# Kernel optimization log

Measured on AMD Instinct MI355X. Metric: run time of the kernel, lower is better.

Reference implementation:

```python
import jax, jax.numpy as jnp
from jax import lax

D_MODEL = 2048
BATCH = 1
SEQ = 8192
DEPTH = 2

GRID_W = 64
CTX_LEN = 256
HEAD_DIM = 128
N_BRANCH = 4
BRANCH_W = D_MODEL // N_BRANCH
A_HEADS = BRANCH_W // HEAD_DIM
A_KV_HEADS = A_HEADS // 2
KV_W = A_KV_HEADS * HEAD_DIM
ROPE_THETA = 10000.0
ROPE_HALF = HEAD_DIM // 4
Q_BLOCK = 128
B_GROUPS = 4
B_GROUP_W = BRANCH_W // B_GROUPS
POOL_WINDOWS = (2, 4, 8, 16)
C_GROUPS = 4
C_GROUP_W = BRANCH_W // C_GROUPS
C_CHUNK = 128
D_HEADS = BRANCH_W // HEAD_DIM
NA_WIN_H = 8
NA_WIN_W = 16
FFN_HIDDEN = -(-(8 * D_MODEL) // (3 * 256)) * 256
EPS = 1e-6

A_Q0 = 0
A_K0 = A_Q0 + A_HEADS * HEAD_DIM
A_V0 = A_K0 + KV_W
A_END = A_V0 + KV_W
B0 = A_END
B_END = B0 + BRANCH_W
C_U0 = B_END
C_V0 = C_U0 + BRANCH_W
C_END = C_V0 + BRANCH_W
D_Q0 = C_END
D_K0 = D_Q0 + D_HEADS * HEAD_DIM
D_V0 = D_K0 + D_HEADS * HEAD_DIM
D_END = D_V0 + D_HEADS * HEAD_DIM
G0 = D_END
IN_COLS = G0 + N_BRANCH * D_MODEL


def _rms(x, g):
    xf = x.astype(jnp.float32)
    y = xf * lax.rsqrt(jnp.mean(xf * xf, axis=-1, keepdims=True) + EPS)
    return (y * g.astype(jnp.float32)).astype(x.dtype)


def _layernorm(x, g, b):
    xf = x.astype(jnp.float32)
    mu = jnp.mean(xf, axis=-1, keepdims=True)
    var = jnp.mean(jnp.square(xf - mu), axis=-1, keepdims=True)
    y = (xf - mu) * lax.rsqrt(var + EPS) * g.astype(jnp.float32) + b.astype(jnp.float32)
    return y.astype(x.dtype)


def _modulate(h, shift, scale):
    return h * (1.0 + scale) + shift


def _heads(a):
    return a.reshape(a.shape[:-1] + (-1, HEAD_DIM))


def _rope_tables(n):
    t = jnp.arange(n)
    row = (t // GRID_W).astype(jnp.float32)
    col = (t % GRID_W).astype(jnp.float32)
    inv = ROPE_THETA ** (-jnp.arange(ROPE_HALF, dtype=jnp.float32) / ROPE_HALF)
    ang = jnp.concatenate([row[:, None] * inv, col[:, None] * inv], axis=-1)
    return jnp.cos(ang), jnp.sin(ang)


def _apply_rope(x, cos, sin):
    b, n, h, d = x.shape
    xr = x.reshape(b, n, h, 2, 2, ROPE_HALF)
    x1, x2 = xr[..., 0, :], xr[..., 1, :]
    cs = cos.reshape(n, 2, ROPE_HALF)[None, :, None].astype(x.dtype)
    sn = sin.reshape(n, 2, ROPE_HALF)[None, :, None].astype(x.dtype)
    return jnp.stack([x1 * cs - x2 * sn, x2 * cs + x1 * sn], axis=-2).reshape(b, n, h, d)


def _block_attention(q, k, v):
    b, n, h, d = q.shape
    hkv = k.shape[2]
    g = h // hkv
    qb = q.reshape(b, n // Q_BLOCK, Q_BLOCK, hkv, g, d).transpose(1, 0, 2, 3, 4, 5)
    scale = d ** -0.5

    def one(qblk):
        s = jnp.einsum('bqkgd,bskd->bkgqs', qblk, k).astype(jnp.float32) * scale
        p = jax.nn.softmax(s, axis=-1).astype(v.dtype)
        return jnp.einsum('bkgqs,bskd->bqkgd', p, v)

    o = lax.map(one, qb)
    return o.transpose(1, 0, 2, 3, 4, 5).reshape(b, n, h * d)


def _pool_mix(p, w, scale):
    b, n, _ = p.shape
    pg = p.reshape(b, n, B_GROUPS, B_GROUP_W).astype(jnp.float32)
    cs = jnp.concatenate([jnp.zeros_like(pg[:, :1]), jnp.cumsum(pg, axis=1)], axis=1)
    t = jnp.arange(n)[:, None]
    half = jnp.array(POOL_WINDOWS, jnp.int32)[None, :] // 2
    lo = jnp.clip(t - half, 0, n)
    hi = jnp.clip(t + half, 0, n)
    gidx = jnp.arange(B_GROUPS)[None, :]
    win = cs[:, hi, gidx] - cs[:, lo, gidx]
    mean = win / (hi - lo).astype(jnp.float32)[None, :, :, None]
    dlt = (mean - pg).astype(p.dtype)
    y = jnp.einsum('bngc,gce->bnge', dlt, w).reshape(b, n, BRANCH_W)
    return y * scale


def _chunk_mlp(u, v, g, bn, ws, bs):
    b, n, _ = v.shape
    vn = _layernorm(v, g, bn).reshape(b, n // C_CHUNK, C_CHUNK, C_GROUPS, C_GROUP_W)
    mixed = jnp.einsum('gpq,bkqgc->bkpgc', ws, vn) + bs.T[None, None, :, :, None]
    return u * mixed.reshape(b, n, BRANCH_W)


def _neighbourhood_attention(q, k, v, k_ctx, v_ctx, rpb, rows):
    b, n, h, d = q.shape
    wh = min(NA_WIN_H, rows)
    qg = q.reshape(b, rows, GRID_W, h, d)
    kg = k.reshape(b, rows, GRID_W, h, d)
    vg = v.reshape(b, rows, GRID_W, h, d)
    r = jnp.arange(rows)
    r0 = jnp.clip(r - wh // 2, 0, rows - wh)
    dr_idx = r0[:, None] + jnp.arange(wh)[None, :] - r[:, None] + (NA_WIN_H - 1)
    cc = jnp.arange(GRID_W)
    c0 = jnp.clip(cc - NA_WIN_W // 2, 0, GRID_W - NA_WIN_W)
    col_idx = c0[:, None] + jnp.arange(NA_WIN_W)[None, :]
    dc_idx = col_idx - cc[:, None] + (NA_WIN_W - 1)
    rpb_cols = rpb[:, :, dc_idx]
    scale = d ** -0.5
    n_loc = wh * NA_WIN_W

    def one_row(args):
        q_row, start, dr = args
        k_rows = lax.dynamic_slice_in_dim(kg, start, wh, axis=1)
        v_rows = lax.dynamic_slice_in_dim(vg, start, wh, axis=1)
        k_win = k_rows[:, :, col_idx]
        v_win = v_rows[:, :, col_idx]
        bias = rpb_cols[:, dr].transpose(0, 2, 1, 3).astype(jnp.float32)
        s_loc = jnp.einsum('bchd,bicjhd->bhcij', q_row, k_win).astype(jnp.float32) * scale + bias
        s_ctx = jnp.einsum('bchd,blhd->bhcl', q_row, k_ctx).astype(jnp.float32) * scale
        s = jnp.concatenate([s_loc.reshape(b, h, GRID_W, n_loc), s_ctx], axis=-1)
        p = jax.nn.softmax(s, axis=-1).astype(v.dtype)
        p_loc = p[..., :n_loc].reshape(b, h, GRID_W, wh, NA_WIN_W)
        p_ctx = p[..., n_loc:]
        return (jnp.einsum('bhcij,bicjhd->bchd', p_loc, v_win)
                + jnp.einsum('bhcl,blhd->bchd', p_ctx, v_ctx))

    o = lax.map(one_row, (qg.transpose(1, 0, 2, 3, 4), r0, dr_idx))
    return o.transpose(1, 0, 2, 3, 4).reshape(b, n, h * d)


def _merge(outs, gate_logits, w_br, w_o):
    y = jnp.einsum('bnik,ikd->bnid', outs, w_br)
    gates = jax.nn.sigmoid(gate_logits.reshape(y.shape))
    return jnp.sum(gates * y, axis=2) @ w_o


def _swiglu(h, wg, wu, wd):
    return (jax.nn.silu(h @ wg) * (h @ wu)) @ wd


def setup_inputs(seed: int = 0) -> dict:
    key = jax.random.key(seed)
    ks = jax.random.split(key, 25)
    L, D = DEPTH, D_MODEL

    def nrm(k, shape, s):
        return jax.random.normal(k, shape, jnp.float32) * s

    def gain(k, shape):
        return 1.0 + 0.02 * jax.random.normal(k, shape, jnp.float32)

    return {
        'x': nrm(ks[0], (BATCH, SEQ, D), 1.0),
        'c': nrm(ks[1], (BATCH, D), 1.0),
        'ctx': nrm(ks[2], (BATCH, CTX_LEN, D), 1.0),
        'c_ctx': nrm(ks[3], (D,), 1.0),
        'ada_w': nrm(ks[4], (L, D, 6 * D), 0.5 * D ** -0.5),
        'ada_b': nrm(ks[5], (L, 6 * D), 0.01),
        'norm_pre_mix': gain(ks[6], (L, D)),
        'norm_post_mix': gain(ks[7], (L, D)),
        'norm_pre_ffn': gain(ks[8], (L, D)),
        'norm_post_ffn': gain(ks[9], (L, D)),
        'w_in': nrm(ks[10], (L, D, IN_COLS), D ** -0.5),
        'a_q_norm': gain(ks[11], (L, HEAD_DIM)),
        'a_k_norm': gain(ks[12], (L, HEAD_DIM)),
        'b_w': nrm(ks[13], (L, B_GROUPS, B_GROUP_W, B_GROUP_W), B_GROUP_W ** -0.5),
        'b_scale': gain(ks[14], (L, BRANCH_W)),
        'c_norm_g': gain(ks[15], (L, BRANCH_W)),
        'c_norm_b': nrm(ks[16], (L, BRANCH_W), 0.02),
        'c_ws': nrm(ks[17], (L, C_GROUPS, C_CHUNK, C_CHUNK), C_CHUNK ** -0.5),
        'c_bs': gain(ks[18], (L, C_GROUPS, C_CHUNK)),
        'd_rpb': nrm(ks[19], (L, D_HEADS, 2 * NA_WIN_H - 1, 2 * NA_WIN_W - 1), 0.1),
        'w_br': nrm(ks[20], (L, N_BRANCH, BRANCH_W, D), BRANCH_W ** -0.5),
        'w_o': nrm(ks[21], (L, D, D), D ** -0.5),
        'w_gate': nrm(ks[22], (L, D, FFN_HIDDEN), D ** -0.5),
        'w_up': nrm(ks[23], (L, D, FFN_HIDDEN), D ** -0.5),
        'w_down': nrm(ks[24], (L, FFN_HIDDEN, D), FFN_HIDDEN ** -0.5),
    }


def reference(x, c, ctx, c_ctx, ada_w, ada_b, norm_pre_mix, norm_post_mix, norm_pre_ffn,
              norm_post_ffn, w_in, a_q_norm, a_k_norm, b_w, b_scale, c_norm_g, c_norm_b,
              c_ws, c_bs, d_rpb, w_br, w_o, w_gate, w_up, w_down):
    n = x.shape[1]
    rows = n // GRID_W
    cos, sin = _rope_tables(n)
    xl, xc = x, ctx
    for layer in range(DEPTH):
        last = layer == DEPTH - 1
        w = w_in[layer]
        mod_l = (jax.nn.silu(c) @ ada_w[layer] + ada_b[layer])[:, None, :]
        mod_c = (jax.nn.silu(c_ctx) @ ada_w[layer] + ada_b[layer])[None, None, :]
        sh_l, sc_l, g_l, shf_l, scf_l, gf_l = jnp.split(mod_l, 6, axis=-1)
        sh_c, sc_c, g_c, shf_c, scf_c, gf_c = jnp.split(mod_c, 6, axis=-1)

        hl = _modulate(_rms(xl, norm_pre_mix[layer]), sh_l, sc_l)
        hc = _modulate(_rms(xc, norm_pre_mix[layer]), sh_c, sc_c)

        if last:
            pc_a = hc @ w[:, A_K0:A_END]
            pc_d = hc @ w[:, D_K0:D_END]
        else:
            pc = hc @ w
            pc_a = pc[..., A_K0:A_END]
            pc_d = pc[..., D_K0:D_END]
        ka_c = _rms(_heads(pc_a[..., :KV_W]), a_k_norm[layer])
        va_c = _heads(pc_a[..., KV_W:])
        kd_c = _heads(pc_d[..., :BRANCH_W])
        vd_c = _heads(pc_d[..., BRANCH_W:])

        pl = hl @ w
        qa = _apply_rope(_rms(_heads(pl[..., A_Q0:A_K0]), a_q_norm[layer]), cos, sin)
        ka = _apply_rope(_rms(_heads(pl[..., A_K0:A_V0]), a_k_norm[layer]), cos, sin)
        va = _heads(pl[..., A_V0:A_END])
# ... rest of the reference not shown
```

## Files before the change

### kernel.hip

```cpp
#include <hip/hip_runtime.h>
#include <hip/hip_cooperative_groups.h>
#include <cstdio>
#include <cstdint>
namespace cg = cooperative_groups;

#ifndef MK_COOP
#define MK_COOP 1
#endif

typedef unsigned short bf16_t;
typedef short bf16x8 __attribute__((ext_vector_type(8)));
typedef float f32x4 __attribute__((ext_vector_type(4)));
typedef unsigned u32x4 __attribute__((ext_vector_type(4)));
typedef unsigned u32x2 __attribute__((ext_vector_type(2)));

constexpr int DM = 2048, SEQ = 8192, CTXL = 256, MR = SEQ + CTXL, NIN = 12288, FF = 5632, HD = 128, GW = 64;
constexpr int A_Q0 = 0, A_K0 = 512, A_V0 = 768, B0 = 1024, C_U0 = 1536, C_V0 = 2048, D_Q0 = 2560, D_K0 = 3072, D_V0 = 3584, G0 = 4096;
constexpr float EPS = 1e-6f;
constexpr int NTHR = 512, NWAVE = 8;
constexpr int LDS_BYTES = 147456;

enum { I_X = 0, I_C, I_CTX, I_CCTX, I_ADAW, I_ADAB, I_NPRE_MIX, I_NPOST_MIX, I_NPRE_FFN, I_NPOST_FFN, I_WIN, I_AQN, I_AKN, I_BW, I_BSCALE,
       I_CNG, I_CNB, I_CWS, I_CBS, I_RPB, I_WBR, I_WO, I_WG, I_WU, I_WD, N_IN };

constexpr size_t MiB = 1u << 20;
constexpr size_t WS_CTL = 0, CTL_BYTES = 1 * MiB;
constexpr size_t CTL_MOD = 256 * 1024;
constexpr size_t WS_W = 2 * MiB, WPL = 131 * MiB;
constexpr size_t W_IN = 0, W_BR = 48 * MiB, W_O = 56 * MiB, W_GU = 64 * MiB, W_D = 108 * MiB, W_B = 130 * MiB;
constexpr size_t WS_X = 264 * MiB;
constexpr size_t WS_XN = 330 * MiB;
constexpr size_t WS_PL = 363 * MiB;
constexpr size_t WS_H = WS_PL;
constexpr size_t WS_OUTS = 561 * MiB;
constexpr size_t WS_DLT = 594 * MiB;
constexpr size_t WS_MRG = 603 * MiB;
constexpr size_t WS_MRGB = 669 * MiB;
constexpr size_t WS_END = 702 * MiB;

struct Args { const float* in[N_IN]; float* out; unsigned char* ws; int ph_lo, ph_hi; };

__device__ __forceinline__ unsigned f2bf(float f) { unsigned u = __builtin_bit_cast(unsigned, f); return (u + 0x7fffu + ((u >> 16) & 1u)) >> 16; }
__device__ __forceinline__ unsigned pk2(float lo, float hi) { return f2bf(lo) | (f2bf(hi) << 16); }
__device__ __forceinline__ float bflo(unsigned w) { return __builtin_bit_cast(float, w << 16); }
__device__ __forceinline__ float bfhi(unsigned w) { return __builtin_bit_cast(float, w & 0xffff0000u); }
__device__ __forceinline__ float bf2f(bf16_t h) { return __builtin_bit_cast(float, (unsigned)h << 16); }
__device__ __forceinline__ float wave_sum(float v) {
#pragma unroll
    for (int o = 32; o >= 1; o >>= 1) v += __shfl_xor(v, o);
    return v;
}
__device__ __forceinline__ int otid() { int t = threadIdx.x; asm volatile("" : "+v"(t)); return t; }
__device__ __forceinline__ float sigmoidf_(float x) { return __builtin_amdgcn_rcpf(1.f + __expf(-x)); }
__device__ __forceinline__ float siluf_(float x) { return x * __builtin_amdgcn_rcpf(1.f + __expf(-x)); }

struct Unit { int pm, pn; };
struct Gemm { const bf16_t* A; const bf16_t* Bt; int lda, ldb, K; };
constexpr int NXCD = 8, WGM = 8;
struct StaticOrder {
    int nM, nN, nwg, G, c;
    __device__ void init(int M, int N, int G_, int c_) { nM = M / 256; nN = N / 256; nwg = nM * nN; G = G_; c = c_; }
    __device__ bool next(int i, Unit& u) const {
        const long L = (long)i * G + c; if (L >= nwg) return false;
        int wgid = (int)L; { const int q = nwg / NXCD, r = nwg % NXCD, xcd = wgid % NXCD, off = wgid / NXCD; wgid = (xcd < r ? xcd * (q + 1) : r * (q + 1) + (xcd - r) * q) + off; }
        const int nig = WGM * nN, gid = wgid / nig, fm = gid * WGM, gsz = (nM - fm) < WGM ? (nM - fm) : WGM;
        u.pm = fm + ((wgid % nig) % gsz); u.pn = (wgid % nig) / gsz; return true;
    }
    __device__ __forceinline__ void a_ready(const Unit&) const {}
    __device__ __forceinline__ void done(const Unit&) const {}
};
struct MergeOrder {
    StaticOrder base;
    __device__ bool next(int i, Unit& u) const { Unit t; if (!base.next(i >> 2, t)) return false; const int pass = i & 3; u.pm = pass * 33 + t.pm; u.pn = pass * 8 + t.pn; return true; }
    __device__ __forceinline__ void a_ready(const Unit&) const {}
    __device__ __forceinline__ void done(const Unit&) const {}
};

struct EpiIn {
    static constexpr bool PERM = true, AFTER_DRAIN = false, KHOOK = false;
    bf16_t* PL;
    __device__ __forceinline__ void operator()(const f32x4 (&acc)[2][2][4][2], const Unit& u, int wr, int wc, int fr, int fq) const {
        const bool gate = u.pn >= (G0 / 256);
#pragma unroll
        for (int ai = 0; ai < 2; ++ai)
#pragma unroll
            for (int m = 0; m < 4; ++m) {
                const int row = u.pm * 256 + ai * 128 + wr * 64 + m * 16 + fr;
#pragma unroll
                for (int bj = 0; bj < 2; ++bj) {
                    const int col = u.pn * 256 + bj * 128 + wc * 32 + 8 * fq;
                    f32x4 v0 = acc[ai][bj][m][0], v1 = acc[ai][bj][m][1];
                    if (gate) {
#pragma unroll
                        for (int e = 0; e < 4; ++e) { v0[e] = sigmoidf_(v0[e]); v1[e] = sigmoidf_(v1[e]); }
                    }
                    u32x4 w; w.x = pk2(v0[0], v0[1]); w.y = pk2(v0[2], v0[3]); w.z = pk2(v1[0], v1[1]); w.w = pk2(v1[2], v1[3]);
                    *(u32x4*)(PL + (size_t)row * NIN + col) = w;
                }
            }
    }
};
struct EpiScale {
    static constexpr bool PERM = true, AFTER_DRAIN = false, KHOOK = false;
    bf16_t* O; int ldc; const float* scale;
    __device__ __forceinline__ void operator()(const f32x4 (&acc)[2][2][4][2], const Unit& u, int wr, int wc, int fr, int fq) const {
#pragma unroll
        for (int bj = 0; bj < 2; ++bj) {
            const int col = u.pn * 256 + bj * 128 + wc * 32 + 8 * fq;
            const f32x4 s0 = *(const f32x4*)(scale + col), s1 = *(const f32x4*)(scale + col + 4);
#pragma unroll
            for (int ai = 0; ai < 2; ++ai)
#pragma unroll
                for (int m = 0; m < 4; ++m) {
                    const int row = u.pm * 256 + ai * 128 + wr * 64 + m * 16 + fr;
                    const f32x4 v0 = acc[ai][bj][m][0] * s0, v1 = acc[ai][bj][m][1] * s1;
                    u32x4 w; w.x = pk2(v0[0], v0[1]); w.y = pk2(v0[2], v0[3]); w.z = pk2(v1[0], v1[1]); w.w = pk2(v1[2], v1[3]);
                    *(u32x4*)(O + (size_t)row * ldc + col) = w;
                }
        }
    }
};
struct EpiMerge {
    static constexpr bool PERM = true, AFTER_DRAIN = false, KHOOK = true;
    const bf16_t* PL; bf16_t* MRGB;
    __device__ __forceinline__ void khook(f32x4 (&acc)[2][2][4][2], const Unit& u, int s, int wr, int wc, int fr, int fq) const {
#pragma unroll
        for (int ai = 0; ai < 2; ++ai)
#pragma unroll
            for (int m = 0; m < 4; ++m) {
                const int row = u.pm * 256 + ai * 128 + wr * 64 + m * 16 + fr;
#pragma unroll
                for (int bj = 0; bj < 2; ++bj) {
                    const int col = u.pn * 256 + bj * 128 + wc * 32 + 8 * fq;
                    const bf16_t* gp = PL + (size_t)row * NIN + G0 + (s - 1) * DM + col;
                    const u32x4 ga = *(const u32x4*)gp, gb = *(const u32x4*)(gp + DM);
                    f32x4& v0 = acc[ai][bj][m][0]; f32x4& v1 = acc[ai][bj][m][1];
                    v0[0] *= bflo(ga.x) * __builtin_amdgcn_rcpf(fmaxf(bflo(gb.x), 1e-30f)); v0[1] *= bfhi(ga.x) * __builtin_amdgcn_rcpf(fmaxf(bfhi(gb.x), 1e-30f));
                    v0[2] *= bflo(ga.y) * __builtin_amdgcn_rcpf(fmaxf(bflo(gb.y), 1e-30f)); v0[3] *= bfhi(ga.y) * __builtin_amdgcn_rcpf(fmaxf(bfhi(gb.y), 1e-30f));
                    v1[0] *= bflo(ga.z) * __builtin_amdgcn_rcpf(fmaxf(bflo(gb.z), 1e-30f)); v1[1] *= bfhi(ga.z) * __builtin_amdgcn_rcpf(fmaxf(bfhi(gb.z), 1e-30f));
                    v1[2] *= bflo(ga.w) * __builtin_amdgcn_rcpf(fmaxf(bflo(gb.w), 1e-30f)); v1[3] *= bfhi(ga.w) * __builtin_amdgcn_rcpf(fmaxf(bfhi(gb.w), 1e-30f));
                }
            }
        asm volatile("s_waitcnt vmcnt(0)" ::: "memory");
    }
    __device__ __forceinline__ void operator()(const f32x4 (&acc)[2][2][4][2], const Unit& u, int wr, int wc, int fr, int fq) const {
#pragma unroll
        for (int ai = 0; ai < 2; ++ai)
#pragma unroll
            for (int m = 0; m < 4; ++m) {
                const int row = u.pm * 256 + ai * 128 + wr * 64 + m * 16 + fr;
#pragma unroll
                for (int bj = 0; bj < 2; ++bj) {
                    const int col = u.pn * 256 + bj * 128 + wc * 32 + 8 * fq;
                    const u32x4 gw = *(const u32x4*)(PL + (size_t)row * NIN + G0 + 3 * DM + col);
                    f32x4 v0 = acc[ai][bj][m][0], v1 = acc[ai][bj][m][1];
                    v0[0] *= bflo(gw.x); v0[1] *= bfhi(gw.x); v0[2] *= bflo(gw.y); v0[3] *= bfhi(gw.y);
                    v1[0] *= bflo(gw.z); v1[1] *= bfhi(gw.z); v1[2] *= bflo(gw.w); v1[3] *= bfhi(gw.w);
                    u32x4 w; w.x = pk2(v0[0], v0[1]); w.y = pk2(v0[2], v0[3]); w.z = pk2(v1[0], v1[1]); w.w = pk2(v1[2], v1[3]);
                    *(u32x4*)(MRGB + (size_t)row * DM + col) = w;
                }
            }
    }
};
struct EpiF32 {
    static constexpr bool PERM = true, AFTER_DRAIN = false, KHOOK = false;
    float* Y; int ldc;
    __device__ __forceinline__ void operator()(const f32x4 (&acc)[2][2][4][2], const Unit& u, int wr, int wc, int fr, int fq) const {
#pragma unroll
        for (int ai = 0; ai < 2; ++ai)
#pragma unroll
            for (int m = 0; m < 4; ++m) {
                const int row = u.pm * 256 + ai * 128 + wr * 64 + m * 16 + fr;
#pragma unroll
                for (int bj = 0; bj < 2; ++bj) {
                    const int col = u.pn * 256 + bj * 128 + wc * 32 + 8 * fq;
                    float* yp = Y + (size_t)row * ldc + col;
                    *(f32x4*)yp = acc[ai][bj][m][0]; *(f32x4*)(yp + 4) = acc[ai][bj][m][1];
                }
            }
// ... 500 lines not shown
    *(bf16x8*)(K_lds + (b) * SHM_K + KSWZ(sr, kc)) = sr_[i].ks0;                       \
    *(bf16x8*)(K_lds + (b) * SHM_K + KSWZ(32 + sr, kc)) = sr_[i].ks1; } while (0)
#define SWAIT() do { if constexpr (SD == 2) asm volatile("s_waitcnt vmcnt(4)" ::: "memory"); else asm volatile("s_waitcnt vmcnt(0)" ::: "memory"); } while (0)
#define RESC(a) do { if (__any((a) < 1.f)) { if (hi == 0) al_l[r32] = (a); asm volatile("s_waitcnt lgkmcnt(0)" ::: "memory"); \
    _Pragma("unroll") for (int d = 0; d < 4; ++d) _Pragma("unroll") for (int r = 0; r < 16; ++r) o[d][r] *= al_l[crow(r, hi)]; } } while (0)
#define HOOK(P0, P1, j) do { if (MODE == 1) { if ((j) >= n0) na_hook(P0, P1, (base1 >> 6) + (j) - n0, qgr, ((wid & 1) << 5) + r32, hi, rpbh); } } while (0)
  f32x16 pA0, pA1, pB0, pB1; float mnA, mnB, alA, alB; bf16x8 pa0, pa1, pa2, pa3;
  constexpr int SE = 0, SO = SD - 1;
  SLOAD(SE, 0); asm volatile("s_waitcnt vmcnt(0)" ::: "memory"); SWRITE(0, SE); __syncthreads();
  qkt(pA0, pA1, K_lds, qr, r32, hi); HOOK(pA0, pA1, 0); partialSM(pA0, pA1, m_reg, mnA, alA);
  SLOAD(SO, 1); if constexpr (SD == 2) { if (2 < NT) SLOAD(SE, 2); }
  SWAIT(); SWRITE(1, SO); __syncthreads();
  for (int j = 1; j + 1 < NT; j += 2) {
    SBAR(); qkt(pB0, pB1, K_lds + SHM_K, qr, r32, hi); HOOK(pB0, pB1, j);
    finishSM(pA0, pA1, alA, l_reg, pa0, pa1, pa2, pa3); SBAR();
    SLOAD(SO, j + SD); SBAR();
    pv_d0(o, vb0, pa0, pa1, pa2, pa3); partialSM(pB0, pB1, m_reg, mnB, alB);
    __syncthreads(); SWAIT(); SWRITE(0, SE);
    RESC(alB); __syncthreads();
    SBAR(); qkt(pA0, pA1, K_lds, qr, r32, hi); HOOK(pA0, pA1, j + 1);
    finishSM(pB0, pB1, alB, l_reg, pa0, pa1, pa2, pa3); SBAR();
    if (SD == 1 || j + 3 < NT) SLOAD(SE, j + 1 + SD); SBAR();
    pv_d0(o, vb0 + SHM_V, pa0, pa1, pa2, pa3); partialSM(pA0, pA1, m_reg, mnA, alA);
    __syncthreads(); SWAIT(); SWRITE(1, SO);
    RESC(alA); __syncthreads();
  }
  SBAR(); qkt(pB0, pB1, K_lds + SHM_K, qr, r32, hi); HOOK(pB0, pB1, NT - 1);
  finishSM(pA0, pA1, alA, l_reg, pa0, pa1, pa2, pa3); SBAR();
  pv_d0(o, vb0, pa0, pa1, pa2, pa3); partialSM(pB0, pB1, m_reg, mnB, alB);
  __syncthreads(); RESC(alB);
  finishSM(pB0, pB1, alB, l_reg, pa0, pa1, pa2, pa3); SBAR();
  pv_d0(o, vb0 + SHM_V, pa0, pa1, pa2, pa3);
  if (hi == 0) li_l[r32] = l_reg; asm volatile("s_waitcnt lgkmcnt(0)" ::: "memory");
  float rli[16];
#pragma unroll
  for (int r = 0; r < 16; ++r) rli[r] = __builtin_amdgcn_rcpf(li_l[crow(r, hi)]);
  if (DIRECT) {
    bf16_t* Ow = Obf + (size_t)(wid * 32) * DM;
#pragma unroll
    for (int r = 0; r < 16; ++r) { const int orow = crow(r, hi);
#pragma unroll
      for (int d0 = 0; d0 < 4; ++d0) Ow[(size_t)orow * DM + d0 * 32 + r32] = (bf16_t)f2bf(o[d0][r] * rli[r]); }
  } else {
    float* Ow = Opart + (size_t)(wid * 32) * 512;
#pragma unroll
    for (int r = 0; r < 16; ++r) { const int orow = crow(r, hi);
#pragma unroll
      for (int d0 = 0; d0 < 4; ++d0) Ow[(size_t)orow * 512 + d0 * 32 + r32] = o[d0][r] * rli[r]; }
    if (hi == 0) LSE[(size_t)(wid * 32 + r32) * 4] = m_reg * (SCALE * 1.4426950408889634f) + log2f(l_reg);
  }
  __syncthreads();
#undef KROW
#undef SLOAD
#undef SWRITE
#undef SWAIT
#undef RESC
#undef HOOK
}
__device__ __forceinline__ void attn_unit_na(const bf16_t* __restrict__ PL, int qrow0, int qcol, int kcol, int vcol, int R0, const float* rpbh, bf16_t* Obf, char* lds) {
  const int tid = otid(), wid = tid >> 6, lane = tid & 63, r32 = lane & 31, hi = lane >> 5;
  constexpr int NT = 16, n0 = 4;
  char* V_lds = lds; char* K_lds = lds + 2 * SHM_V;
  float* wsf = (float*)(lds + 2 * SHM_V + 2 * SHM_K) + wid * 64; float* li_l = wsf; float* al_l = wsf + 32;
  float m_reg = -1e30f, l_reg = 0; f32x16 o[4] = {}; bf16x8 qr[8];
  const bf16_t* Qw = PL + (size_t)(qrow0 + wid * 32 + r32) * NIN + qcol + hi * 8;
#pragma unroll
  for (int d0 = 0; d0 < 8; ++d0) qr[d0] = *reinterpret_cast<const bf16x8*>(Qw + d0 * 16);
  const int qgr = (qrow0 + wid * 32) >> 6, qgc = ((wid & 1) << 5) + r32;
  const int sr = tid >> 4, sc = (tid & 15) * 8, vst0 = v_st(sr, sc), vst1 = v_st(32 + sr, sc);
  const int vb0 = (int)(uintptr_t)V_lds + v_rd_base(lane);
  const bf16_t* Kg = PL + (size_t)sr * NIN + kcol + sc; const bf16_t* Vg = PL + (size_t)sr * NIN + vcol + sc;
  bf16x8 vs0, vs1, ks0, ks1;
#define KROW(j) ((j) < n0 ? SEQ + 64 * (j) : (R0 + (j) - n0) * 64)
#define SLOAD(j) do { const size_t ko_ = (size_t)KROW(j) * NIN; vs0 = *reinterpret_cast<const bf16x8*>(Vg + ko_); vs1 = *reinterpret_cast<const bf16x8*>(Vg + ko_ + (size_t)32 * NIN); \
    ks0 = *reinterpret_cast<const bf16x8*>(Kg + ko_); ks1 = *reinterpret_cast<const bf16x8*>(Kg + ko_ + (size_t)32 * NIN); } while (0)
  SLOAD(0);
  for (int j = 0; j < NT; ++j) {
    asm volatile("s_waitcnt vmcnt(0)" ::: "memory");
    *(bf16x8*)(V_lds + vst0) = vs0; *(bf16x8*)(V_lds + vst1) = vs1;
    *(bf16x8*)(K_lds + KSWZ(sr, sc * 2)) = ks0; *(bf16x8*)(K_lds + KSWZ(32 + sr, sc * 2)) = ks1;
    __syncthreads();
    if (j + 1 < NT) SLOAD(j + 1);
    f32x16 p0, p1; float mn, al; bf16x8 pa0, pa1, pa2, pa3;
    qkt(p0, p1, K_lds, qr, r32, hi);
    if (j >= n0) na_hook(p0, p1, R0 + j - n0, qgr, qgc, hi, rpbh);
    partialSM(p0, p1, m_reg, mn, al);
    if (__any(al < 1.f)) { if (hi == 0) al_l[r32] = al; asm volatile("s_waitcnt lgkmcnt(0)" ::: "memory");
#pragma unroll
      for (int d = 0; d < 4; ++d)
#pragma unroll
        for (int r = 0; r < 16; ++r) o[d][r] *= al_l[crow(r, hi)]; }
    finishSM(p0, p1, al, l_reg, pa0, pa1, pa2, pa3); SBAR();
    pv_d0(o, vb0, pa0, pa1, pa2, pa3);
    __syncthreads();
  }
  if (hi == 0) li_l[r32] = l_reg; asm volatile("s_waitcnt lgkmcnt(0)" ::: "memory");
  bf16_t* Ow = Obf + (size_t)(wid * 32) * DM;
#pragma unroll
  for (int r = 0; r < 16; ++r) { const int orow = crow(r, hi); const float rl = __builtin_amdgcn_rcpf(li_l[orow]);
#pragma unroll
    for (int d0 = 0; d0 < 4; ++d0) Ow[(size_t)orow * DM + d0 * 32 + r32] = (bf16_t)f2bf(o[d0][r] * rl); }
  __syncthreads();
#undef KROW
#undef SLOAD
}
}

__device__ __forceinline__ void phase_small(const Args& a, unsigned char* lds, int vcu, int G, int layer, bool last) {
    const int tid = otid(), wave = tid >> 6, lane = tid & 63;
    const int gw = vcu * NWAVE + wave, NGW = G * NWAVE;
    const int nrows = last ? SEQ : MR;
    for (int row = gw; row < MR; row += NGW) qk_prep_row(a, layer, row, lane);
    for (int row = gw; row < nrows; row += NGW) dlt_row(a, row, lane);
    const int nunits = (nrows / 128) * 4;
    for (int u = G - 1 - vcu; u < nunits; u += G) cmix_unit(a, layer, u, lds);
    const bf16_t* PL = (const bf16_t*)(a.ws + WS_PL); bf16_t* OD = (bf16_t*)(a.ws + WS_OUTS) + 3 * 512;
    const float* rpb = a.in[I_RPB] + layer * 4 * 15 * 31;
    const int nu = 128 + (last ? 0 : 4);
    for (int u = vcu; u < nu; u += G) {
        if (u < 128) { const int h = u & 3, i = u >> 2, R0 = min(max(4 * i - 4, 0), 120);
            att::attn_unit_na(PL, i * 256, D_Q0 + h * HD, D_K0 + h * HD, D_V0 + h * HD, R0, rpb + h * 465, OD + (size_t)(i * 256) * DM + h * HD, (char*)lds); }
        else { const int h = u - 128;
            att::attn_unit<0, true>(PL, SEQ, D_Q0 + h * HD, D_K0 + h * HD, D_V0 + h * HD, 4, SEQ, 4, 0, nullptr, OD + (size_t)SEQ * DM + h * HD, nullptr, nullptr, (char*)lds); }
    }
}
constexpr size_t OPART_LSE = (size_t)2 * SEQ * 512 * 4;
__device__ __forceinline__ void phase_attn_a(const Args& a, unsigned char* lds, int vcu, int G, bool last) {
    const bf16_t* PL = (const bf16_t*)(a.ws + WS_PL); bf16_t* OA = (bf16_t*)(a.ws + WS_OUTS);
    float* Opart = (float*)(a.ws + WS_MRG); float* LSE = (float*)(a.ws + WS_MRG + OPART_LSE);
    const int nu = 256 + (last ? 0 : 4);
    for (int u = vcu; u < nu; u += G) {
        if (u < 256) { const int half = u >> 7, h = (u >> 5) & 3, qb = u & 31, kvh = h >> 1;
            att::attn_unit<0, false>(PL, qb * 256, A_Q0 + h * HD, A_K0 + kvh * HD, A_V0 + kvh * HD, 66, half * 4224, 66, 0, nullptr, nullptr,
                                     Opart + ((size_t)half * SEQ + qb * 256) * 512 + h * HD, LSE + ((size_t)half * SEQ + qb * 256) * 4 + h, (char*)lds); }
        else { const int h = u - 256, kvh = h >> 1;
            att::attn_unit<0, true>(PL, SEQ, A_Q0 + h * HD, A_K0 + kvh * HD, A_V0 + kvh * HD, 4, SEQ, 4, 0, nullptr, OA + (size_t)SEQ * DM + h * HD, nullptr, nullptr, (char*)lds); }
    }
}
__device__ __forceinline__ void phase_combine_a(const Args& a, int vcu, int G) {
    const int tid = otid(), wave = tid >> 6, lane = tid & 63;
    const int gw = vcu * NWAVE + wave, NGW = G * NWAVE;
    const float* Opart = (const float*)(a.ws + WS_MRG); const float* LSE = (const float*)(a.ws + WS_MRG + OPART_LSE); bf16_t* OA = (bf16_t*)(a.ws + WS_OUTS);
    for (int row = gw; row < SEQ; row += NGW) {
        const float l0 = LSE[(size_t)row * 4 + (lane >> 4)], l1 = LSE[((size_t)SEQ + row) * 4 + (lane >> 4)];
        const float mx = fmaxf(l0, l1), w0 = exp2f(l0 - mx), w1 = exp2f(l1 - mx), inv = 1.f / (w0 + w1), c0 = w0 * inv, c1 = w1 * inv;
        const float* p0 = Opart + (size_t)row * 512 + lane * 8; const float* p1 = p0 + (size_t)SEQ * 512;
        const f32x4 a0 = *(const f32x4*)p0, a1 = *(const f32x4*)(p0 + 4), b0 = *(const f32x4*)p1, b1 = *(const f32x4*)(p1 + 4);
        const f32x4 r0 = a0 * c0 + b0 * c1, r1 = a1 * c0 + b1 * c1;
        u32x4 w; w.x = pk2(r0[0], r0[1]); w.y = pk2(r0[2], r0[3]); w.z = pk2(r1[0], r1[1]); w.w = pk2(r1[2], r1[3]);
        *(u32x4*)(OA + (size_t)row * DM + lane * 8) = w;
    }
}

constexpr int NPHASE = 22;
__global__ void __launch_bounds__(NTHR, 2) fwd(Args a) {
    extern __shared__ __attribute__((aligned(16))) unsigned char lds[];
    const int G = gridDim.x, bx = blockIdx.x;
    const int vcu = (G % 8 == 0) ? (bx % 8) * (G / 8) + bx / 8 : bx;
    unsigned char* ws = a.ws;
    const float* MOD = (const float*)(ws + WS_CTL + CTL_MOD);
#if MK_COOP
    cg::grid_group grid = cg::this_grid();
#define SEAM(p) do { if (lo <= (p) && (p) + 1 < hi) grid.sync(); } while (0)
#else
#define SEAM(p) do { } while (0)
#endif
    const int lo = a.ph_lo, hi = a.ph_hi;
#ifndef PHMASK
#define PHMASK 0xffffffu
#endif
#define IN(p) (lo <= (p) && (p) < hi && ((PHMASK >> ((p) < 2 ? (p) : 2 + ((p) - 2) % 10)) & 1u))
    if (IN(0)) { phase_prologue(a, lds, vcu, G); } SEAM(0);
    if (IN(1)) { phase_rows<0>(a, vcu, G, MR, nullptr, nullptr, 0, a.in[I_NPRE_MIX], MOD, 0); } SEAM(1);
    {
        constexpr int l = 0; constexpr bool last = (l == 1); const int pb = 2 + l * 10;
        unsigned char* wb = ws + WS_W + (size_t)l * WPL;
        const float* modl = MOD + (size_t)l * 2 * NIN;
        const int Mrows = last ? SEQ : MR;
        if (IN(pb + 0)) {
            Gemm g{(const bf16_t*)(ws + WS_XN), (const bf16_t*)(wb + W_IN), DM, DM, DM}; StaticOrder S; S.init(MR, NIN, G, bx);
            EpiIn E{(bf16_t*)(ws + WS_PL)}; gemm_phase((PG8_LAS unsigned char*)lds, g, S, E);
        } SEAM(pb + 0);
        if (IN(pb + 1)) { phase_small(a, lds, vcu, G, l, last); } SEAM(pb + 1);
        if (IN(pb + 2)) { phase_attn_a(a, lds, vcu, G, last); } SEAM(pb + 2);
        if (IN(pb + 3)) {
            phase_combine_a(a, vcu, G);
            Gemm g{(const bf16_t*)(ws + WS_DLT), (const bf16_t*)(wb + W_B), 512, 512, 512}; StaticOrder S; S.init(Mrows, 512, G, bx);
            EpiScale E{(bf16_t*)(ws + WS_OUTS) + 512, DM, a.in[I_BSCALE] + l * 512}; gemm_phase((PG8_LAS unsigned char*)lds, g, S, E);
        } SEAM(pb + 3);
        if (IN(pb + 4)) {
            Gemm g{(const bf16_t*)(ws + WS_OUTS), (const bf16_t*)(wb + W_BR), DM, DM, DM}; StaticOrder S; S.init(Mrows, DM, G, bx);
            EpiMerge E{(const bf16_t*)(ws + WS_PL), (bf16_t*)(ws + WS_MRGB)}; gemm_phase((PG8_LAS unsigned char*)lds, g, S, E);
        } SEAM(pb + 4);
        if (IN(pb + 5)) {
            Gemm g{(const bf16_t*)(ws + WS_MRGB), (const bf16_t*)(wb + W_O), DM, DM, DM}; StaticOrder S; S.init(Mrows, DM, G, bx);
            EpiF32 E{(float*)(ws + WS_MRG), DM}; gemm_phase((PG8_LAS unsigned char*)lds, g, S, E);
        } SEAM(pb + 5);
        if (IN(pb + 6)) { phase_rows<1>(a, vcu, G, Mrows, a.in[I_NPOST_MIX] + l * DM, modl, 2, a.in[I_NPRE_FFN] + l * DM, modl, 3); } SEAM(pb + 6);
        if (IN(pb + 7)) {
            Gemm g{(const bf16_t*)(ws + WS_XN), (const bf16_t*)(wb + W_GU), DM, DM, DM}; StaticOrder S; S.init(Mrows, 2 * FF, G, bx);
            EpiSwiglu E{(bf16_t*)(ws + WS_H)}; gemm_phase((PG8_LAS unsigned char*)lds, g, S, E);
        } SEAM(pb + 7);
        if (IN(pb + 8)) {
            Gemm g{(const bf16_t*)(ws + WS_H), (const bf16_t*)(wb + W_D), FF, FF, FF}; StaticOrder S; S.init(Mrows, DM, G, bx);
            EpiF32 E{(float*)(ws + WS_MRG), DM}; gemm_phase((PG8_LAS unsigned char*)lds, g, S, E);
            if (bx >= 8) convert_layer(a, lds, 1, (bx - 8) * NWAVE + (otid() >> 6), (G - 8) * NWAVE);
        } SEAM(pb + 8);
        if (IN(pb + 9)) {
            if (!last) phase_rows<1>(a, vcu, G, MR, a.in[I_NPOST_FFN] + l * DM, modl, 5, a.in[I_NPRE_MIX] + (l + 1) * DM, MOD + (size_t)(l + 1) * 2 * NIN, 0);
            else phase_rows<2>(a, vcu, G, SEQ, a.in[I_NPOST_FFN] + l * DM, modl, 5, nullptr, nullptr, 0);
        }
        if (!last) SEAM(pb + 9);
        }
    {
        constexpr int l = 1; constexpr bool last = (l == 1); const int pb = 2 + l * 10;
        unsigned char* wb = ws + WS_W + (size_t)l * WPL;
        const float* modl = MOD + (size_t)l * 2 * NIN;
        const int Mrows = last ? SEQ : MR;
        if (IN(pb + 0)) {
            Gemm g{(const bf16_t*)(ws + WS_XN), (const bf16_t*)(wb + W_IN), DM, DM, DM}; StaticOrder S; S.init(MR, NIN, G, bx);
            EpiIn E{(bf16_t*)(ws + WS_PL)}; gemm_phase((PG8_LAS unsigned char*)lds, g, S, E);
        } SEAM(pb + 0);
        if (IN(pb + 1)) { phase_small(a, lds, vcu, G, l, last); } SEAM(pb + 1);
        if (IN(pb + 2)) { phase_attn_a(a, lds, vcu, G, last); } SEAM(pb + 2);
        if (IN(pb + 3)) {
            phase_combine_a(a, vcu, G);
            Gemm g{(const bf16_t*)(ws + WS_DLT), (const bf16_t*)(wb + W_B), 512, 512, 512}; StaticOrder S; S.init(Mrows, 512, G, bx);
            EpiScale E{(bf16_t*)(ws + WS_OUTS) + 512, DM, a.in[I_BSCALE] + l * 512}; gemm_phase((PG8_LAS unsigned char*)lds, g, S, E);
        } SEAM(pb + 3);
        if (IN(pb + 4)) {
            Gemm g{(const bf16_t*)(ws + WS_OUTS), (const bf16_t*)(wb + W_BR), DM, DM, DM}; StaticOrder S; S.init(Mrows, DM, G, bx);
            EpiMerge E{(const bf16_t*)(ws + WS_PL), (bf16_t*)(ws + WS_MRGB)}; gemm_phase((PG8_LAS unsigned char*)lds, g, S, E);
        } SEAM(pb + 4);
        if (IN(pb + 5)) {
            Gemm g{(const bf16_t*)(ws + WS_MRGB), (const bf16_t*)(wb + W_O), DM, DM, DM}; StaticOrder S; S.init(Mrows, DM, G, bx);
            EpiF32 E{(float*)(ws + WS_MRG), DM}; gemm_phase((PG8_LAS unsigned char*)lds, g, S, E);
        } SEAM(pb + 5);
        if (IN(pb + 6)) { phase_rows<1>(a, vcu, G, Mrows, a.in[I_NPOST_MIX] + l * DM, modl, 2, a.in[I_NPRE_FFN] + l * DM, modl, 3); } SEAM(pb + 6);
        if (IN(pb + 7)) {
            Gemm g{(const bf16_t*)(ws + WS_XN), (const bf16_t*)(wb + W_GU), DM, DM, DM}; StaticOrder S; S.init(Mrows, 2 * FF, G, bx);
            EpiSwiglu E{(bf16_t*)(ws + WS_H)}; gemm_phase((PG8_LAS unsigned char*)lds, g, S, E);
        } SEAM(pb + 7);
        if (IN(pb + 8)) {
            Gemm g{(const bf16_t*)(ws + WS_H), (const bf16_t*)(wb + W_D), FF, FF, FF}; StaticOrder S; S.init(Mrows, DM, G, bx);
            EpiF32 E{(float*)(ws + WS_MRG), DM}; gemm_phase((PG8_LAS unsigned char*)lds, g, S, E);
        } SEAM(pb + 8);
        if (IN(pb + 9)) {
            if (!last) phase_rows<1>(a, vcu, G, MR, a.in[I_NPOST_FFN] + l * DM, modl, 5, a.in[I_NPRE_MIX] + (l + 1) * DM, MOD + (size_t)(l + 1) * 2 * NIN, 0);
            else phase_rows<2>(a, vcu, G, SEQ, a.in[I_NPOST_FFN] + l * DM, modl, 5, nullptr, nullptr, 0);
        }
        if (!last) SEAM(pb + 9);
        }
#undef IN
#undef SEAM
}

extern "C" void kernel_launch(void* const* d_in, const int* in_sizes, int n_in, void* d_out, int out_size, void* d_ws, size_t ws_size, hipStream_t stream) {
    static int grid = 0;
    if (grid == 0) {
        if (n_in != N_IN || out_size != SEQ * DM || ws_size < WS_END) { fprintf(stderr, "kernel_launch: unexpected shapes (n_in %d out %d ws %zu)\n", n_in, out_size, ws_size); grid = -1; return; }
        if (hipFuncSetAttribute((const void*)fwd, hipFuncAttributeMaxDynamicSharedMemorySize, LDS_BYTES) != hipSuccess) { fprintf(stderr, "kernel_launch: hipFuncSetAttribute failed\n"); grid = -1; return; }
        int dev = 0, cus = 0, per_cu = 0;
        hipGetDevice(&dev); hipDeviceGetAttribute(&cus, hipDeviceAttributeMultiprocessorCount, dev);
        hipOccupancyMaxActiveBlocksPerMultiprocessor(&per_cu, (const void*)fwd, NTHR, LDS_BYTES);
        if (per_cu < 1) { fprintf(stderr, "kernel_launch: occupancy query says %d blocks per CU\n", per_cu); per_cu = 1; }
        (void)hipGetLastError();
        grid = cus * per_cu;
        fprintf(stderr, "kernel_launch: grid %d (cus %d x %d)\n", grid, cus, per_cu);
    }
    if (grid < 0) return;
    hipMemsetAsync((char*)d_ws + WS_CTL, 0, CTL_BYTES, stream);
    Args a{};
    for (int i = 0; i < N_IN; ++i) a.in[i] = (const float*)d_in[i];
    a.out = (float*)d_out; a.ws = (unsigned char*)d_ws;
#if MK_COOP
    a.ph_lo = 0; a.ph_hi = NPHASE;
    void* params[] = {&a};
    hipError_t e = hipLaunchCooperativeKernel((const void*)fwd, dim3(grid), dim3(NTHR), params, LDS_BYTES, stream);
    if (e != hipSuccess) fprintf(stderr, "kernel_launch: cooperative launch failed: %s (grid %d)\n", hipGetErrorString(e), grid);
#else
    for (int p = 0; p < NPHASE; ++p) {
        a.ph_lo = p; a.ph_hi = p + 1;
        hipLaunchKernelGGL(fwd, dim3(grid), dim3(NTHR), LDS_BYTES, stream, a);
    }
#endif
}
```

Before: 3.668 ms.

## Replace cooperative grid sync with hierarchical per-XCD atomic barrier

Adds a two-level software grid barrier. Blocks first arrive on a per-XCD counter, and one representative per XCD then arrives on a global counter, using agent-scope atomics and spin-with-sleep plus a timeout. It replaces cg grid.sync at every phase seam except the first. The goal is to cut the cost of the full-grid barrier across the many phase seams by cutting contention on one global counter. It relies on the workspace barrier words starting zeroed, and a timeout path could silently break synchronisation.

```diff
diff --git a/kernel.hip b/kernel.hip
--- a/kernel.hip
+++ b/kernel.hip
@@ -25,6 +25,7 @@
 
 constexpr size_t MiB = 1u << 20;
 constexpr size_t WS_CTL = 0, CTL_BYTES = 1 * MiB;
+constexpr int CW_BAR = 4096;
 constexpr size_t CTL_MOD = 256 * 1024;
 constexpr size_t WS_W = 2 * MiB, WPL = 131 * MiB;
 constexpr size_t W_IN = 0, W_BR = 48 * MiB, W_O = 56 * MiB, W_GU = 64 * MiB, W_D = 108 * MiB, W_B = 130 * MiB;
@@ -831,6 +832,74 @@
     }
 }
 
+#define XB_TMO      128
+#define XB_XCNT(j)  (256  + 64 * (j))
+#define XB_XSUB(j)  (1280 + 64 * (j))
+#define XB_XGEN(j)  (2304 + 64 * (j))
+#define XB_TOP      3328
+#define XB_TOPGEN   3392
+#define XCD_BAR_WORDS 3456
+#define XB_SPIN_CAP (1u << 18)
+
+__device__ __forceinline__ unsigned xb_ld(unsigned* p)              { return __hip_atomic_load(p, __ATOMIC_RELAXED, __HIP_MEMORY_SCOPE_AGENT); }
+__device__ __forceinline__ unsigned xb_add(unsigned* p, unsigned v) { return __hip_atomic_fetch_add(p, v, __ATOMIC_RELAXED, __HIP_MEMORY_SCOPE_AGENT); }
+__device__ __forceinline__ unsigned xb_xcc_id() { return (unsigned)__builtin_amdgcn_s_getreg((3 << 11) | 20) & 0xFu; }
+#define XB_SPIN(cond, bar) do { unsigned _sp = 0; while (cond) { __builtin_amdgcn_s_sleep(1); \
+    if ((++_sp & 255u) == 0u) { if (xb_ld(&(bar)[XB_TMO])) break; if (_sp > XB_SPIN_CAP) { atomicAdd(&(bar)[XB_TMO], 1u); break; } } } } while (0)
+
+struct XcdBarrier {
+    unsigned* bar; unsigned x;
+    volatile __attribute__((address_space(3))) unsigned* st;
+};
+
+__device__ __forceinline__ XcdBarrier xcd_barrier_post(unsigned* bar, volatile __attribute__((address_space(3))) unsigned* st) {
+    XcdBarrier b; b.bar = bar; b.x = xb_xcc_id(); b.st = st;
+    if (threadIdx.x == 0) (void)xb_add(&bar[XB_XCNT(b.x)], 1u);
+    return b;
+}
+__device__ __forceinline__ void xcd_barrier_complete(unsigned* bar, unsigned x, unsigned& nloc, unsigned& nx) {
+    const unsigned G = gridDim.x * gridDim.y * gridDim.z;
+    unsigned sum, cnt, mine, sp = 0u;
+    for (;;) {
+        sum = 0u; cnt = 0u; mine = 0u;
+#pragma unroll
+        for (unsigned j = 0; j < 16; ++j) { const unsigned c = xb_ld(&bar[XB_XCNT(j)]); sum += c; cnt += (c > 0u) ? 1u : 0u; mine = (j == x) ? c : mine; }
+        if (sum == G) break;
+        __builtin_amdgcn_s_sleep(1);
+        if ((++sp & 255u) == 0u) { if (xb_ld(&bar[XB_TMO])) break; if (sp > XB_SPIN_CAP) { atomicAdd(&bar[XB_TMO], 1u); break; } }
+    }
+    nloc = mine > 0u ? mine : 1u; nx = cnt > 0u ? cnt : 1u;
+}
+
+__device__ __forceinline__ void xcd_barrier(const XcdBarrier& b) {
+    asm volatile("s_waitcnt vmcnt(0)" ::: "memory");
+    __syncthreads();
+    if (threadIdx.x == 0) {
+        unsigned* bar = b.bar;
+        __builtin_amdgcn_s_waitcnt(0);
+        unsigned nloc = b.st[0], nx = b.st[1];
+        if (nloc == 0u) { xcd_barrier_complete(bar, b.x, nloc, nx); b.st[0] = nloc; b.st[1] = nx; }
+        const unsigned old = xb_add(&bar[XB_XSUB(b.x)], 1u);
+        const unsigned gen = old / nloc;
+        if (old + 1u == (gen + 1u) * nloc) {
+            __builtin_amdgcn_fence(__ATOMIC_RELEASE, "agent");
+            asm volatile("s_waitcnt vmcnt(0)" ::: "memory");
+            const unsigned og = xb_add(&bar[XB_TOP], 1u);
+            const unsigned tg = og / nx;
+            if (og + 1u == (tg + 1u) * nx) xb_add(&bar[XB_TOPGEN], 1u);
+            else XB_SPIN(xb_ld(&bar[XB_TOPGEN]) == tg, bar);
+            __builtin_amdgcn_fence(__ATOMIC_ACQUIRE, "agent");
+            xb_add(&bar[XB_XGEN(b.x)], 1u);
+            asm volatile("s_waitcnt vmcnt(0)" ::: "memory");
+        } else {
+            XB_SPIN(xb_ld(&bar[XB_XGEN(b.x)]) == gen, bar);
+            __builtin_amdgcn_fence(__ATOMIC_ACQUIRE, "agent");
+            asm volatile("s_waitcnt vmcnt(0)" ::: "memory");
+        }
+    }
+    __syncthreads();
+}
+
 constexpr int NPHASE = 22;
 __global__ void __launch_bounds__(NTHR, 2) fwd(Args a) {
     extern __shared__ __attribute__((aligned(16))) unsigned char lds[];
@@ -840,7 +909,11 @@
     const float* MOD = (const float*)(ws + WS_CTL + CTL_MOD);
 #if MK_COOP
     cg::grid_group grid = cg::this_grid();
-#define SEAM(p) do { if (lo <= (p) && (p) + 1 < hi) grid.sync(); } while (0)
+    volatile __attribute__((address_space(3))) unsigned* MISC = (volatile __attribute__((address_space(3))) unsigned*)((__attribute__((address_space(3))) unsigned char*)lds + (LDS_BYTES - 64));
+    if (threadIdx.x < 2) MISC[threadIdx.x] = 0u;
+    __syncthreads();
+    const XcdBarrier xbar = xcd_barrier_post((unsigned*)(ws + WS_CTL) + CW_BAR, MISC);
+#define SEAM(p) do { if (lo <= (p) && (p) + 1 < hi) { if ((p) == 0) grid.sync(); else xcd_barrier(xbar); } } while (0)
 #else
 #define SEAM(p) do { } while (0)
 #endif
```

Result: faster. 3.265 ms (-11.0%).
